# Kernel optimization log

Measured on AMD Instinct MI355X. Metric: run time of the kernel, lower is better.

Reference implementation:

```python
"""Hybrid decoder trunk: DEPTH layers of [adaLN-modulated RMSNorm -> parallel head groups
(short gated convolution mixer | chunked causal spatial-gating MLP) -> one output projection]
+ [adaLN-modulated RMSNorm -> SwiGLU FFN], then a final RMSNorm.

Inputs:
  x       (BATCH, SEQ, D_MODEL) float32   residual stream
  c       (BATCH, D_MODEL)      float32   per-sequence conditioning vector
  per-layer parameters stacked on a leading DEPTH axis.
Output:
  y       (BATCH, SEQ, D_MODEL) float32
"""
import jax, jax.numpy as jnp
from jax import lax
import numpy as np

D_MODEL = 1024
BATCH = 16
SEQ = 2048
DEPTH = 2

MIX_WIDTH = D_MODEL
CONV_WIDTH = MIX_WIDTH // 2
SGU_WIDTH = MIX_WIDTH - CONV_WIDTH
HEAD_DIM = 64
SGU_HEADS = SGU_WIDTH // HEAD_DIM
CONV_K = 3
CHUNK = 128
IN_COLS = 3 * CONV_WIDTH + 2 * SGU_WIDTH
D_FF = ((8 * D_MODEL // 3 + 255) // 256) * 256
N_MOD = 6
EPS = 1e-6


def rmsnorm(x, g):
    xf = x.astype(jnp.float32)
    xf = xf * lax.rsqrt(jnp.mean(xf * xf, axis=-1, keepdims=True) + EPS)
    return xf.astype(x.dtype) * g


def short_conv_mixer(bg, cg, h, conv_w):
    z = cg * h
    zp = jnp.pad(z, ((0, 0), (CONV_K - 1, 0), (0, 0)))
    s = z.shape[1]
    conv = sum(conv_w[k] * zp[:, k:k + s, :] for k in range(CONV_K))
    return bg * conv


def chunked_sgu_mixer(u, v, v_norm, w_s, b_s):
    bsz, s, _ = u.shape
    n_chunks = s // CHUNK
    v = rmsnorm(v, v_norm)
    vc = v.reshape(bsz, n_chunks, CHUNK, SGU_HEADS, HEAD_DIM)
    mask = jnp.tril(jnp.ones((CHUNK, CHUNK), dtype=w_s.dtype))
    ws = w_s * mask[None]
    mixed = jnp.einsum('hij,bcjhd->bcihd', ws, vc)
    mixed = mixed + jnp.transpose(b_s)[None, None, :, :, None]
    return u * mixed.reshape(bsz, s, SGU_WIDTH)


def setup_inputs(seed: int = 0) -> dict:
    key = jax.random.key(seed)
    ks = jax.random.split(key, 20)
    f32 = jnp.float32
    nrm = lambda k, shape, scale: jax.random.normal(k, shape, f32) * scale
    gain = lambda k, shape: 1.0 + 0.02 * jax.random.normal(k, shape, f32)
    return {
        "x": nrm(ks[0], (BATCH, SEQ, D_MODEL), 1.0),
        "c": nrm(ks[1], (BATCH, D_MODEL), 1.0),
        "w_mod": nrm(ks[2], (DEPTH, D_MODEL, N_MOD * D_MODEL), D_MODEL ** -0.5),
        "b_mod": nrm(ks[3], (DEPTH, N_MOD * D_MODEL), 0.01),
        "norm_mix": gain(ks[4], (DEPTH, D_MODEL)),
        "w_in": nrm(ks[5], (DEPTH, D_MODEL, IN_COLS), D_MODEL ** -0.5),
        "conv_w": nrm(ks[6], (DEPTH, CONV_K, CONV_WIDTH), CONV_K ** -0.5),
        "v_norm": gain(ks[7], (DEPTH, SGU_WIDTH)),
        "w_s": nrm(ks[8], (DEPTH, SGU_HEADS, CHUNK, CHUNK), CHUNK ** -0.5),
        "b_s": gain(ks[9], (DEPTH, SGU_HEADS, CHUNK)),
        "out_norm_a": gain(ks[10], (DEPTH, CONV_WIDTH)),
        "out_norm_b": gain(ks[11], (DEPTH, SGU_WIDTH)),
        "w_out": nrm(ks[12], (DEPTH, MIX_WIDTH, D_MODEL), MIX_WIDTH ** -0.5),
        "norm_ffn": gain(ks[13], (DEPTH, D_MODEL)),
        "w_up": nrm(ks[14], (DEPTH, D_MODEL, 2 * D_FF), D_MODEL ** -0.5),
        "w_down": nrm(ks[15], (DEPTH, D_FF, D_MODEL), D_FF ** -0.5),
        "norm_final": gain(ks[16], (D_MODEL,)),
    }


def reference(x, c, w_mod, b_mod, norm_mix, w_in, conv_w, v_norm, w_s, b_s,
              out_norm_a, out_norm_b, w_out, norm_ffn, w_up, w_down, norm_final):
    c_act = jax.nn.silu(c)
    for l in range(DEPTH):
        mod = c_act @ w_mod[l] + b_mod[l]
        sh_m, sc_m, g_m, sh_f, sc_f, g_f = [m[:, None, :] for m in jnp.split(mod, N_MOD, axis=-1)]

        h = rmsnorm(x, norm_mix[l]) * (1.0 + sc_m) + sh_m
        proj = h @ w_in[l]
        bg, cg, hc, u, v = jnp.split(
            proj, np.cumsum([CONV_WIDTH, CONV_WIDTH, CONV_WIDTH, SGU_WIDTH])[:4].tolist(), axis=-1)
        y_a = short_conv_mixer(bg, cg, hc, conv_w[l])
        y_b = chunked_sgu_mixer(jax.nn.gelu(u), jax.nn.gelu(v), v_norm[l], w_s[l], b_s[l])
        y_mix = jnp.concatenate([rmsnorm(y_a, out_norm_a[l]), rmsnorm(y_b, out_norm_b[l])], axis=-1)
        x = x + g_m * (y_mix @ w_out[l])

        h = rmsnorm(x, norm_ffn[l]) * (1.0 + sc_f) + sh_f
        gate, up = jnp.split(h @ w_up[l], 2, axis=-1)
        x = x + g_f * ((jax.nn.silu(gate) * up) @ w_down[l])

    return rmsnorm(x, norm_final)
```

## Files before the change

### kernel.hip

```cpp
#include <hip/hip_runtime.h>
#include <hip/hip_cooperative_groups.h>
#include <cstdio>
#include <cstdint>
namespace cg = cooperative_groups;
#define MK_PER_PHASE 0
#define PROBE_MASK 0
#define PROBE_LAYER 0
namespace pg8 {
#define PG8_LAS __attribute__((address_space(3)))
typedef unsigned short bf16_t;
typedef short bf16x8 __attribute__((ext_vector_type(8)));
typedef float f32x4 __attribute__((ext_vector_type(4)));
typedef unsigned u32x4 __attribute__((ext_vector_type(4)));
constexpr int BM = 256, BK = 64, HALF = 128, HTB = HALF * BK * 2  , STAGE_BYTES = 8 * HTB, NXCD = 8, WGM = 4;

__host__ __device__ __forceinline__ int lds_byte(int r, int c) { const int st = (r >> 4) * 2 + (c >> 5), rr = r & 15, cc = c & 31, ob = rr * 64 + cc * 2; return st * 1024 + (ob ^ (((ob >> 9) & 1) << 5)); }
__host__ __device__ __forceinline__ void stage_rc(int b, int& R, int& C) { const int st = b / 1024, sb = b % 1024, swz = sb ^ (((sb >> 9) & 1) << 5); R = (st >> 1) * 16 + swz / 64; C = (st & 1) * 32 + (swz % 64) / 2; }
__host__ __device__ __forceinline__ int perm32(int rho) { const int n = rho >> 4, i = rho & 15; return 8 * (i >> 2) + 4 * n + (i & 3); }

struct Unit { int pm, pn; };
struct Gemm { const bf16_t* A; const bf16_t* Bt; int M, N, K; };

struct StaticOrder {
    int nM, nN, nwg, G, c;
// ... 182 lines not shown
#define PG8_LDA(dst, b, h) do { _Pragma("unroll") for (int m = 0; m < 4; ++m) _Pragma("unroll") for (int k = 0; k < 2; ++k) dst[m][k] = *(const PG8_LAS bf16x8*)(lds + PG8_SA(b, h) + aoff + m * 2048 + k * 1024); } while (0)
#define PG8_LDB(dst, b, h) do { _Pragma("unroll") for (int n = 0; n < 2; ++n) _Pragma("unroll") for (int k = 0; k < 2; ++k) dst[n][k] = *(const PG8_LAS bf16x8*)(lds + PG8_SB(b, h) + boff + n * 2048 + k * 1024); } while (0)
#define PG8_MMA(ai, bj, At, Bt) do { __builtin_amdgcn_s_setprio(1); _Pragma("unroll") for (int m = 0; m < 4; ++m) _Pragma("unroll") for (int n = 0; n < 2; ++n) _Pragma("unroll") for (int k = 0; k < 2; ++k) \
        acc[ai][bj][m][n] = __builtin_amdgcn_mfma_f32_16x16x32_bf16(Bt[n][k], At[m][k], acc[ai][bj][m][n], 0, 0, 0); __builtin_amdgcn_s_setprio(0); } while (0)
#define PG8_WAIT_V(n) asm volatile("s_waitcnt vmcnt(" #n ")" ::: "memory")
#define PG8_WAIT_L(n) asm volatile("s_waitcnt lgkmcnt(" #n ")" ::: "memory")
#define PG8_BAR __builtin_amdgcn_s_barrier()
#define PG8_SCHED __builtin_amdgcn_sched_barrier(0)
    Unit cur, nxt; int ui = 0;
    if (!S.next(0, cur)) return;
    f32x4 acc[2][2][4][2];
#pragma unroll
    for (int a = 0; a < 2; ++a)
#pragma unroll
        for (int b = 0; b < 2; ++b)
#pragma unroll
            for (int m = 0; m < 4; ++m)
#pragma unroll
                for (int n = 0; n < 2; ++n) acc[a][b][m][n] = (f32x4){0.f, 0.f, 0.f, 0.f};
    bf16x8 At[4][2], B0[2][2], B1[2][2];
    const char* cA = (const char*)g.A + (size_t)cur.pm * tstep; const char* cB = (const char*)g.Bt + (size_t)cur.pn * tstep;
    S.a_ready(cur);
    if constexpr (SP2) {
        PG8_STAGE(PG8_SB(0, 0), cB, voffB); PG8_STAGE(PG8_SB(0, 1), cB + hstep, voffB); PG8_STAGE(PG8_SA(0, 0), cA, voffA); PG8_STAGE(PG8_SA(0, 1), cA + hstep, voffA);
        if (wr == 1) PG8_BAR;
        PG8_WAIT_V(2); PG8_BAR;
        PG8_STAGE(PG8_SB(1, 0), cB + kstep, voffB); PG8_STAGE(PG8_SA(1, 0), cA + kstep, voffA); PG8_STAGE(PG8_SB(1, 1), cB + hstep + kstep, voffB);
        PG8_WAIT_V(6); PG8_BAR;
    } else {
        PG8_STAGE(PG8_SB(0, 0), cB, voffB); PG8_STAGE(PG8_SA(0, 0), cA, voffA); PG8_STAGE(PG8_SB(0, 1), cB + hstep, voffB); PG8_STAGE(PG8_SA(0, 1), cA + hstep, voffA);
        if (wr == 1) PG8_BAR;
        PG8_WAIT_V(4); PG8_BAR;
        PG8_STAGE(PG8_SB(1, 0), cB + kstep, voffB); PG8_STAGE(PG8_SA(1, 0), cA + kstep, voffA); PG8_STAGE(PG8_SB(1, 1), cB + hstep + kstep, voffB);
        PG8_WAIT_V(6); PG8_BAR;
    }
    for (;;) {
        const bool has_next = S.next(ui + 1, nxt);
        const char* nA = has_next ? (const char*)g.A + (size_t)nxt.pm * tstep : cA; const char* nB = has_next ? (const char*)g.Bt + (size_t)nxt.pn * tstep : cB;
        for (int t = 0; t < nt; t += 2) {
            const bool last = (t == nt - 2);
            const char* a1 = cA + (size_t)(t + 1) * kstep;
            const char* a2 = last ? nA : cA + (size_t)(t + 2) * kstep; const char* b2 = last ? nB : cB + (size_t)(t + 2) * kstep;
            const char* a3 = a2 + kstep; const char* b3 = b2 + kstep;
            if (last && has_next) S.a_ready(nxt);
            if constexpr (SP2) {
            PG8_LDB(B0, 0, 0); PG8_LDB(B1, 0, 1); PG8_SCHED; PG8_LDA(At, 0, 0); PG8_STAGE(PG8_SA(1, 1), a1 + hstep, voffA);
            PG8_WAIT_V(8); PG8_WAIT_L(0); PG8_BAR; PG8_MMA(0, 0, At, B0); PG8_MMA(0, 1, At, B1); PG8_BAR; PG8_SCHED;
            PG8_LDA(At, 0, 1); PG8_STAGE(PG8_SB(0, 0), b2, voffB); PG8_STAGE(PG8_SB(0, 1), b2 + hstep, voffB); PG8_STAGE(PG8_SA(0, 0), a2, voffA);
            PG8_WAIT_V(8); PG8_WAIT_L(0); PG8_BAR; PG8_MMA(1, 0, At, B0); PG8_MMA(1, 1, At, B1); PG8_BAR; PG8_SCHED;
            PG8_LDB(B0, 1, 0); PG8_LDB(B1, 1, 1); PG8_SCHED; PG8_LDA(At, 1, 0); PG8_STAGE(PG8_SA(0, 1), a2 + hstep, voffA);
            PG8_WAIT_V(8); PG8_WAIT_L(0); PG8_BAR; PG8_MMA(0, 0, At, B0); PG8_MMA(0, 1, At, B1); PG8_BAR; PG8_SCHED;
            PG8_LDA(At, 1, 1); PG8_STAGE(PG8_SB(1, 0), b3, voffB); PG8_STAGE(PG8_SB(1, 1), b3 + hstep, voffB); PG8_STAGE(PG8_SA(1, 0), a3, voffA);
            PG8_WAIT_V(8); PG8_WAIT_L(0); PG8_BAR; PG8_MMA(1, 0, At, B0); PG8_MMA(1, 1, At, B1); PG8_BAR; PG8_SCHED;
            } else {
            PG8_LDB(B0, 0, 0); PG8_SCHED; PG8_LDA(At, 0, 0); PG8_STAGE(PG8_SA(1, 1), a1 + hstep, voffA);
            PG8_WAIT_L(8); PG8_BAR; PG8_WAIT_L(0); PG8_MMA(0, 0, At, B0); PG8_BAR; PG8_SCHED;
            PG8_LDB(B1, 0, 1); PG8_STAGE(PG8_SB(0, 0), b2, voffB);
            PG8_BAR; PG8_WAIT_L(0); PG8_MMA(0, 1, At, B1); PG8_BAR;
            PG8_LDA(At, 0, 1); PG8_STAGE(PG8_SA(0, 0), a2, voffA);
            PG8_BAR; PG8_WAIT_L(0); PG8_MMA(1, 0, At, B0); PG8_BAR; PG8_SCHED;
            PG8_STAGE(PG8_SB(0, 1), b2 + hstep, voffB);
            PG8_WAIT_V(6); PG8_BAR; PG8_MMA(1, 1, At, B1); PG8_BAR;
            PG8_LDB(B0, 1, 0); PG8_SCHED; PG8_LDA(At, 1, 0); PG8_STAGE(PG8_SA(0, 1), a2 + hstep, voffA);
            PG8_WAIT_L(8); PG8_BAR; PG8_WAIT_L(0); PG8_MMA(0, 0, At, B0); PG8_BAR; PG8_SCHED;
            PG8_LDB(B1, 1, 1); PG8_STAGE(PG8_SB(1, 0), b3, voffB);
            PG8_BAR; PG8_WAIT_L(0); PG8_MMA(0, 1, At, B1); PG8_BAR;
            PG8_LDA(At, 1, 1); PG8_STAGE(PG8_SA(1, 0), a3, voffA);
            PG8_BAR; PG8_WAIT_L(0); PG8_MMA(1, 0, At, B0); PG8_BAR; PG8_SCHED;
            PG8_STAGE(PG8_SB(1, 1), b3 + hstep, voffB);
            PG8_WAIT_V(6); PG8_BAR; PG8_MMA(1, 1, At, B1); PG8_BAR;
            }
        }
        if constexpr (ALIGN_EPI) { if (wr == 0) PG8_BAR; }
        if constexpr (!Epi::AFTER_DRAIN) { E(acc, cur, wr, wc, fr, fq); S.done(cur); }
        if (!has_next) break;
#pragma unroll
        for (int a = 0; a < 2; ++a)
#pragma unroll
            for (int b = 0; b < 2; ++b)
#pragma unroll
                for (int m = 0; m < 4; ++m)
#pragma unroll
                    for (int n = 0; n < 2; ++n) acc[a][b][m][n] = (f32x4){0.f, 0.f, 0.f, 0.f};
        cur = nxt; cA = nA; cB = nB; ++ui;
        if constexpr (ALIGN_EPI) { if (wr == 1) PG8_BAR; }
    }
    PG8_WAIT_V(0);
    if constexpr (!ALIGN_EPI) { if (wr == 0) PG8_BAR; }
    PG8_BAR;
    if constexpr (Epi::AFTER_DRAIN) { E.fused(acc, cur, wr, wc, fr, fq, lds, wid, lane); S.done(cur); }
#undef PG8_SA
#undef PG8_SB
#undef PG8_STAGE
#undef PG8_LDA
#undef PG8_LDB
#undef PG8_MMA
#undef PG8_WAIT_V
#undef PG8_WAIT_L
#undef PG8_BAR
#undef PG8_SCHED
}
}

constexpr int DM = 1024, BATCH = 16, SEQ = 2048, M = BATCH * SEQ, DEPTH = 2, NIN = 2560, FF = 2816, NUP = 2 * FF, PROJW = 2048, NMOD = 6 * DM;
constexpr float EPS = 1e-6f;
constexpr int NWAVES = 8, NTHR = 512;
constexpr size_t MiB = 1u << 20;
constexpr size_t WS_WIN = 0, WS_WOUT = 10 * MiB, WS_WUP = 14 * MiB, WS_WDN = 36 * MiB, WS_WSB = 47 * MiB, WS_MOD = 48 * MiB, WS_CTL = 49 * MiB, CTL_BYTES = 16384;
constexpr size_t WS_H = 64 * MiB, WS_PROJ = 128 * MiB, WS_Y = 256 * MiB, WS_ACT = 128 * MiB  , WS_X1 = 320 * MiB, WS_END = 448 * MiB;
static_assert(WS_ACT + (size_t)M * FF * 2 <= WS_X1 && WS_PROJ + (size_t)M * PROJW * 2 <= WS_Y && WS_Y + (size_t)M * DM * 2 <= WS_X1, "ws map");
constexpr int VL_STRIDE = 68, VL_WAVE_BYTES = 128 * VL_STRIDE * 2, SSQV_OFF = 8 * VL_WAVE_BYTES, RSV_OFF = SSQV_OFF + 4096, SSQ2_OFF = RSV_OFF + 512, RSW_OFF = SSQ2_OFF + 4096  , LDS_BYTES = 152 * 1024, MISC_OFF = LDS_BYTES - 64;
static_assert(RSW_OFF + 4096 <= LDS_BYTES - 64, "lds map");

#define LAS __attribute__((address_space(3)))
typedef unsigned short bf16;
typedef unsigned v4u __attribute__((ext_vector_type(4)));
typedef unsigned v2u __attribute__((ext_vector_type(2)));
typedef float f32x4 __attribute__((ext_vector_type(4)));
typedef float f32x16 __attribute__((ext_vector_type(16)));
typedef short bf16x8 __attribute__((ext_vector_type(8)));
#define LDS_WAIT() asm volatile("s_waitcnt lgkmcnt(0)" ::: "memory")
__device__ __forceinline__ unsigned f2bf(float f) { unsigned u = __builtin_bit_cast(unsigned, f); return (u + 0x7fffu + ((u >> 16) & 1u)) >> 16; }
__device__ __forceinline__ unsigned pk2(float lo, float hi) { return f2bf(lo) | (f2bf(hi) << 16); }
__device__ __forceinline__ float bflo(unsigned w) { return __builtin_bit_cast(float, w << 16); }
__device__ __forceinline__ float bfhi(unsigned w) { return __builtin_bit_cast(float, w & 0xffff0000u); }
__device__ __forceinline__ float wave_sum(float v) {
#pragma unroll
    for (int o = 1; o < 64; o <<= 1) v += __shfl_xor(v, o);
    return v;
}

#define XB_TMO      128
#define XB_XCNT(j)  (256  + 64 * (j))
#define XB_XSUB(j)  (1280 + 64 * (j))
#define XB_XGEN(j)  (2304 + 64 * (j))
#define XB_TOP      3328
#define XB_TOPGEN   3392
#define XCD_BAR_WORDS 3456
#define XB_SPIN_CAP (1u << 18)

__device__ __forceinline__ unsigned xb_ld(unsigned* p)              { return __hip_atomic_load(p, __ATOMIC_RELAXED, __HIP_MEMORY_SCOPE_AGENT); }
__device__ __forceinline__ unsigned xb_add(unsigned* p, unsigned v) { return __hip_atomic_fetch_add(p, v, __ATOMIC_RELAXED, __HIP_MEMORY_SCOPE_AGENT); }
__device__ __forceinline__ unsigned xb_xcc_id() { return (unsigned)__builtin_amdgcn_s_getreg((3 << 11) | 20) & 0xFu; }
#define XB_SPIN(cond, bar) do { unsigned _sp = 0; while (cond) { __builtin_amdgcn_s_sleep(1); \
    if ((++_sp & 255u) == 0u) { if (xb_ld(&(bar)[XB_TMO])) break; if (_sp > XB_SPIN_CAP) { atomicAdd(&(bar)[XB_TMO], 1u); break; } } } } while (0)

struct XcdBarrier {
    unsigned* bar; unsigned x;
    volatile LAS unsigned* st;
};

__device__ __forceinline__ XcdBarrier xcd_barrier_post(unsigned* bar, volatile LAS unsigned* st) {
    XcdBarrier b; b.bar = bar; b.x = xb_xcc_id(); b.st = st;
    if (threadIdx.x == 0) (void)xb_add(&bar[XB_XCNT(b.x)], 1u);
    return b;
}
__device__ __forceinline__ void xcd_barrier_complete(unsigned* bar, unsigned x, unsigned& nloc, unsigned& nx) {
    const unsigned G = gridDim.x * gridDim.y * gridDim.z;
    unsigned sum, cnt, mine, sp = 0u;
    for (;;) {
        sum = 0u; cnt = 0u; mine = 0u;
#pragma unroll
        for (unsigned j = 0; j < 16; ++j) { const unsigned c = xb_ld(&bar[XB_XCNT(j)]); sum += c; cnt += (c > 0u) ? 1u : 0u; mine = (j == x) ? c : mine; }
        if (sum == G) break;
        __builtin_amdgcn_s_sleep(1);
        if ((++sp & 255u) == 0u) { if (xb_ld(&bar[XB_TMO])) break; if (sp > XB_SPIN_CAP) { atomicAdd(&bar[XB_TMO], 1u); break; } }
    }
    nloc = mine > 0u ? mine : 1u; nx = cnt > 0u ? cnt : 1u;
}

__device__ __forceinline__ void xcd_barrier(const XcdBarrier& b) {
    asm volatile("s_waitcnt vmcnt(0)" ::: "memory");
    __syncthreads();
    if (threadIdx.x == 0) {
        unsigned* bar = b.bar; unsigned bx = b.x; asm volatile("" : "+s"(bar), "+s"(bx));
        __builtin_amdgcn_s_waitcnt(0);
        unsigned nloc = b.st[0], nx = b.st[1];
        if (nloc == 0u) { xcd_barrier_complete(bar, bx, nloc, nx); b.st[0] = nloc; b.st[1] = nx; }
        const unsigned old = xb_add(&bar[XB_XSUB(bx)], 1u);
        const unsigned gen = old / nloc;
        if (old + 1u == (gen + 1u) * nloc) {
            __builtin_amdgcn_fence(__ATOMIC_RELEASE, "agent");
            asm volatile("s_waitcnt vmcnt(0)" ::: "memory");
            const unsigned og = xb_add(&bar[XB_TOP], 1u);
            const unsigned tg = og / nx;
            if (og + 1u == (tg + 1u) * nx) xb_add(&bar[XB_TOPGEN], 1u);
            else XB_SPIN(xb_ld(&bar[XB_TOPGEN]) == tg, bar);
            __builtin_amdgcn_fence(__ATOMIC_ACQUIRE, "agent");
            xb_add(&bar[XB_XGEN(bx)], 1u);
            asm volatile("s_waitcnt vmcnt(0)" ::: "memory");
        } else {
            XB_SPIN(xb_ld(&bar[XB_XGEN(bx)]) == gen, bar);
            __builtin_amdgcn_fence(__ATOMIC_ACQUIRE, "agent");
            asm volatile("s_waitcnt vmcnt(0)" ::: "memory");
        }
    }
    __syncthreads();
}

struct Params { const float* in[17]; float* out; unsigned char* ws; int ph_lo, ph_hi; };
enum { I_X = 0, I_C, I_WMOD, I_BMOD, I_NMIX, I_WIN, I_CONVW, I_VNORM, I_WS, I_BS, I_ONA, I_ONB, I_WOUT, I_NFFN, I_WUP, I_WDOWN, I_NFINAL };

template <int MAP> __device__ __forceinline__ int src_col(int r) {
    if (MAP == 1) { if (r < 512 || r >= 1536) return r; const int q = r - 512, j = q >> 8, h = (q >> 7) & 1, i = q & 127; return 512 + h * 512 + 128 * j + i; }
    if (MAP == 2) { const int j = r >> 8, h = (r >> 7) & 1, i = r & 127; return h * FF + 128 * j + i; }
    return r;
}
template <int MAP> __device__ __forceinline__ void transpose_item(const float* W, int K, int N, bf16* WT, LAS float* scr, int item, int lane) {
    const int nblk = N / 32, kb = item / nblk, nb = item % nblk, k0 = 64 * kb, r0 = 32 * nb, n0 = src_col<MAP>(r0);
    float tv[32];
#pragma unroll
    for (int i = 0; i < 32; ++i) tv[i] = __builtin_nontemporal_load(W + (size_t)(k0 + 2 * i + (lane >> 5)) * N + n0 + (lane & 31));
#pragma unroll
    for (int i = 0; i < 32; ++i) scr[(2 * i + (lane >> 5)) * 33 + (lane & 31)] = tv[i];
    LDS_WAIT(); asm volatile("" ::: "memory");
    const int c = lane & 7;
#pragma unroll
    for (int j = 0; j < 4; ++j) { const int n = (lane >> 3) + 8 * j; const LAS float* s = scr + (8 * c) * 33 + n;
        v4u o; o.x = pk2(s[0 * 33], s[1 * 33]); o.y = pk2(s[2 * 33], s[3 * 33]); o.z = pk2(s[4 * 33], s[5 * 33]); o.w = pk2(s[6 * 33], s[7 * 33]);
        *(v4u*)(WT + (size_t)(r0 + n) * K + k0 + 8 * c) = o; }
    LDS_WAIT(); asm volatile("" ::: "memory");
}

__device__ __forceinline__ void norm_phase(const float* X, const float* gamma, const float* modl, int sh_off, int sc_off, bf16* Hout, int gw, int NGW, int lane) {
    constexpr int NR = 2;
    f32x4 g[4];
#pragma unroll
    for (int j = 0; j < 4; ++j) g[j] = ((const f32x4*)gamma)[64 * j + lane];
    for (int m0 = gw * NR; m0 < M; m0 += NGW * NR) {
        f32x4 v[NR][4];
#pragma unroll
        for (int r = 0; r < NR; ++r)
#pragma unroll
            for (int j = 0; j < 4; ++j) v[r][j] = __builtin_nontemporal_load((const f32x4*)(X + (size_t)(m0 + r) * DM) + lane + 64 * j);
        const float* mb = modl + (size_t)(m0 >> 11) * NMOD;
        f32x4 sc[4], sh[4];
#pragma unroll
        for (int j = 0; j < 4; ++j) { sc[j] = ((const f32x4*)(mb + sc_off))[64 * j + lane] + 1.0f; sh[j] = ((const f32x4*)(mb + sh_off))[64 * j + lane]; }
#pragma unroll
        for (int r = 0; r < NR; ++r) {
            float s = 0.f;
#pragma unroll
            for (int j = 0; j < 4; ++j) s += (v[r][j].x * v[r][j].x + v[r][j].y * v[r][j].y) + (v[r][j].z * v[r][j].z + v[r][j].w * v[r][j].w);
            const float rs = 1.0f / sqrtf(wave_sum(s) * (1.f / DM) + EPS);
            unsigned long long* o8 = (unsigned long long*)(Hout + (size_t)(m0 + r) * DM) + lane;
#pragma unroll
            for (int j = 0; j < 4; ++j) { const f32x4 o = (v[r][j] * rs) * g[j] * sc[j] + sh[j];
                o8[64 * j] = (unsigned long long)pk2(o.x, o.y) | ((unsigned long long)pk2(o.z, o.w) << 32); }
        }
    }
}

__device__ __forceinline__ void norm_phase_b(const bf16* X, const float* gamma, const float* modl, int sh_off, int sc_off, bf16* Hout, int gw, int NGW, int lane) {
    constexpr int NR = 4;
    f32x4 g[2][2];
#pragma unroll
    for (int j = 0; j < 2; ++j) { g[j][0] = ((const f32x4*)gamma)[2 * (64 * j + lane)]; g[j][1] = ((const f32x4*)gamma)[2 * (64 * j + lane) + 1]; }
    for (int m0 = gw * NR; m0 < M; m0 += NGW * NR) {
        v4u w[NR][2];
#pragma unroll
        for (int r = 0; r < NR; ++r)
#pragma unroll
            for (int j = 0; j < 2; ++j) w[r][j] = ((const v4u*)(X + (size_t)(m0 + r) * DM) + lane)[64 * j];
        const float* mb = modl + (size_t)(m0 >> 11) * NMOD;
        f32x4 sc[2][2], sh[2][2];
#pragma unroll
        for (int j = 0; j < 2; ++j)
#pragma unroll
            for (int q = 0; q < 2; ++q) { sc[j][q] = ((const f32x4*)(mb + sc_off))[2 * (64 * j + lane) + q] + 1.0f; sh[j][q] = ((const f32x4*)(mb + sh_off))[2 * (64 * j + lane) + q]; }
#pragma unroll
        for (int r = 0; r < NR; ++r) {
            f32x4 v[2][2]; float s = 0.f;
#pragma unroll
            for (int j = 0; j < 2; ++j) { const v4u ww = w[r][j];
                v[j][0] = (f32x4){bflo(ww.x), bfhi(ww.x), bflo(ww.y), bfhi(ww.y)}; v[j][1] = (f32x4){bflo(ww.z), bfhi(ww.z), bflo(ww.w), bfhi(ww.w)};
#pragma unroll
                for (int q = 0; q < 2; ++q) s += (v[j][q].x * v[j][q].x + v[j][q].y * v[j][q].y) + (v[j][q].z * v[j][q].z + v[j][q].w * v[j][q].w); }
            const float rs = 1.0f / sqrtf(wave_sum(s) * (1.f / DM) + EPS);
            v4u* o16 = (v4u*)(Hout + (size_t)(m0 + r) * DM) + lane;
#pragma unroll
            for (int j = 0; j < 2; ++j) { f32x4 o[2];
#pragma unroll
                for (int q = 0; q < 2; ++q) o[q] = (v[j][q] * rs) * g[j][q] * sc[j][q] + sh[j][q];
                v4u ow; ow.x = pk2(o[0].x, o[0].y); ow.y = pk2(o[0].z, o[0].w); ow.z = pk2(o[1].x, o[1].y); ow.w = pk2(o[1].z, o[1].w);
                o16[64 * j] = ow; }
        }
    }
}

__device__ __forceinline__ void conv_phase(const bf16* PROJ, const float* convw, const float* ga, bf16* Y, int gw, int NGW, int lane) {
    float w0[8], w1[8], w2[8], gg[8];
#pragma unroll
    for (int e = 0; e < 8; ++e) { w0[e] = convw[8 * lane + e]; w1[e] = convw[512 + 8 * lane + e]; w2[e] = convw[1024 + 8 * lane + e]; gg[e] = ga[8 * lane + e]; }
    for (int run = gw; run < M / 16; run += NGW) {
        const int r0 = run * 16;
        float zm1[8], zm2[8];
        if ((r0 & (SEQ - 1)) == 0) {
#pragma unroll
            for (int e = 0; e < 8; ++e) { zm1[e] = 0.f; zm2[e] = 0.f; }
        } else {
            const v4u a = *(const v4u*)(PROJ + (size_t)(r0 - 1) * PROJW + 512 + 8 * lane), b = *(const v4u*)(PROJ + (size_t)(r0 - 2) * PROJW + 512 + 8 * lane);
            zm1[0] = bflo(a.x); zm1[1] = bfhi(a.x); zm1[2] = bflo(a.y); zm1[3] = bfhi(a.y); zm1[4] = bflo(a.z); zm1[5] = bfhi(a.z); zm1[6] = bflo(a.w); zm1[7] = bfhi(a.w);
            zm2[0] = bflo(b.x); zm2[1] = bfhi(b.x); zm2[2] = bflo(b.y); zm2[3] = bfhi(b.y); zm2[4] = bflo(b.z); zm2[5] = bfhi(b.z); zm2[6] = bflo(b.w); zm2[7] = bfhi(b.w);
        }
#pragma unroll 4
        for (int t = 0; t < 16; ++t) {
            const size_t row = (size_t)(r0 + t);
            const v4u zr = *(const v4u*)(PROJ + row * PROJW + 512 + 8 * lane), br = *(const v4u*)(PROJ + row * PROJW + 8 * lane);
            float zc[8], bg[8], ya[8];
            zc[0] = bflo(zr.x); zc[1] = bfhi(zr.x); zc[2] = bflo(zr.y); zc[3] = bfhi(zr.y); zc[4] = bflo(zr.z); zc[5] = bfhi(zr.z); zc[6] = bflo(zr.w); zc[7] = bfhi(zr.w);
            bg[0] = bflo(br.x); bg[1] = bfhi(br.x); bg[2] = bflo(br.y); bg[3] = bfhi(br.y); bg[4] = bflo(br.z); bg[5] = bfhi(br.z); bg[6] = bflo(br.w); bg[7] = bfhi(br.w);
            float s = 0.f;
#pragma unroll
            for (int e = 0; e < 8; ++e) { ya[e] = bg[e] * (w0[e] * zm2[e] + w1[e] * zm1[e] + w2[e] * zc[e]); s += ya[e] * ya[e]; zm2[e] = zm1[e]; zm1[e] = zc[e]; }
            const float rs = 1.0f / sqrtf(wave_sum(s) * (1.f / 512.f) + EPS);
            v4u o; o.x = pk2(ya[0] * rs * gg[0], ya[1] * rs * gg[1]); o.y = pk2(ya[2] * rs * gg[2], ya[3] * rs * gg[3]);
            o.z = pk2(ya[4] * rs * gg[4], ya[5] * rs * gg[5]); o.w = pk2(ya[6] * rs * gg[6], ya[7] * rs * gg[7]);
            *(v4u*)(Y + row * DM + 8 * lane) = o;
        }
    }
}

__device__ __forceinline__ void sgu_phase(LAS unsigned char* lds, const bf16* PROJp, const bf16* Wsb  , const float* vnorm, const float* bs, const float* gb, bf16* Yp,
                                          int tid, int wave, int lane) {
    const int h = wave;
    LAS bf16* VL = (LAS bf16*)(lds + h * VL_WAVE_BYTES);
    LAS float* SSQV = (LAS float*)(lds + SSQV_OFF);
    LAS float* RSV = (LAS float*)(lds + RSV_OFF);
    LAS float* SSQ2 = (LAS float*)(lds + SSQ2_OFF);
    const int r8 = lane >> 3, c8 = lane & 7, il = lane & 31, kg = lane >> 5;
    LAS float* const ssqv_w = SSQV + h * 128 + r8; LAS float* const rsv_r = RSV + r8; LAS bf16* const vl_rc = VL + r8 * VL_STRIDE + 8 * c8;
    LAS bf16* const vl_id = VL + il * VL_STRIDE + 4 * kg; LAS float* const ssq2_w = SSQ2 + h * 128 + il; LAS float* const rsw = (LAS float*)(lds + RSW_OFF) + h * 128;
    const unsigned voff_row = (unsigned)(r8 * PROJW + 8 * c8) * 2u;
    const unsigned voff_gu = (unsigned)(il * PROJW + 4 * kg) * 2u;
    const unsigned voff_w = (unsigned)(il * 128 + 8 * kg) * 2u;
    const unsigned voff_y = (unsigned)(r8 * DM + 8 * c8) * 2u;
    const char* const wbase = (const char*)(Wsb + (size_t)h * 128 * 128);
    const char* const vnb = (const char*)(vnorm + 64 * h);
    int item = blockIdx.x;
    if (item >= M / 128) return;
    for (;;) {
        const size_t t0 = (size_t)item * 128;
        v4u raw[16];
        { const char* vb = (const char*)(PROJp + t0 * PROJW + 1536 + 64 * h); unsigned vr = voff_row; asm volatile("" : "+v"(vr));
#pragma unroll
          for (int it = 0; it < 16; ++it) raw[it] = *(const v4u*)(vb + (size_t)it * (8 * PROJW * 2) + vr); }
#pragma unroll
        for (int it = 0; it < 16; ++it) {
            const v4u a = raw[it];
            float s = (bflo(a.x) * bflo(a.x) + bfhi(a.x) * bfhi(a.x)) + (bflo(a.y) * bflo(a.y) + bfhi(a.y) * bfhi(a.y)) + (bflo(a.z) * bflo(a.z) + bfhi(a.z) * bfhi(a.z)) + (bflo(a.w) * bflo(a.w) + bfhi(a.w) * bfhi(a.w));
            s += __shfl_xor(s, 1); s += __shfl_xor(s, 2); s += __shfl_xor(s, 4);
            if (c8 == 0) ssqv_w[8 * it] = s;
        }
        __syncthreads();
        if (tid < 128) { float s = 0.f;
#pragma unroll
            for (int w = 0; w < 8; ++w) s += SSQV[w * 128 + tid];
            RSV[tid] = 1.0f / sqrtf(s * (1.f / 512.f) + EPS); }
        __syncthreads();
#pragma unroll
        for (int it = 0; it < 16; ++it) {
            const float r = rsv_r[8 * it]; const v4u a = raw[it];
            v2u lo, hi; lo.x = pk2(bflo(a.x) * r, bfhi(a.x) * r); lo.y = pk2(bflo(a.y) * r, bfhi(a.y) * r); hi.x = pk2(bflo(a.z) * r, bfhi(a.z) * r); hi.y = pk2(bflo(a.w) * r, bfhi(a.w) * r);
            *(LAS v2u*)(vl_rc + it * 8 * VL_STRIDE) = lo; *(LAS v2u*)(vl_rc + it * 8 * VL_STRIDE + 4) = hi;
        }
        const int nitem = item + (int)gridDim.x; const bool has_next = nitem < M / 128;
        LDS_WAIT(); asm volatile("" ::: "memory");
        bf16x8 vf[8][2];
#pragma unroll
        for (int ks = 0; ks < 8; ++ks)
#pragma unroll
            for (int nb = 0; nb < 2; ++nb)
#pragma unroll
                for (int e = 0; e < 8; ++e) vf[ks][nb][e] = (short)VL[(16 * ks + 8 * kg + e) * VL_STRIDE + 32 * nb + il];
        LDS_WAIT(); asm volatile("" ::: "memory");
#pragma unroll
        for (int mb = 0; mb < 4; ++mb) {
            const int i = 32 * mb + il;
            const char* gub = (const char*)(PROJp + (t0 + 32 * mb) * PROJW + 1024 + 64 * h); unsigned vg = voff_gu, vw = voff_w, vv = (unsigned)(16 * kg); asm volatile("" : "+v"(vg), "+v"(vw), "+v"(vv));
            v2u gu[2][4];
#pragma unroll
            for (int nb = 0; nb < 2; ++nb)
#pragma unroll
                for (int blk = 0; blk < 4; ++blk) gu[nb][blk] = *(const v2u*)(gub + vg + (32 * nb + 8 * blk) * 2);
            f32x16 acc[2];
#pragma unroll
            for (int nb = 0; nb < 2; ++nb)
#pragma unroll
                for (int r = 0; r < 16; ++r) acc[nb][r] = 0.f;
            const char* wb = wbase + (size_t)(32 * mb) * 128 * 2;
#pragma unroll
            for (int ks = 0; ks < 2 * (mb + 1); ++ks) {
                const bf16x8 wf = *(const bf16x8*)(wb + vw + ks * 32);
                acc[0] = __builtin_amdgcn_mfma_f32_32x32x16_bf16(vf[ks][0], wf, acc[0], 0, 0, 0);
                acc[1] = __builtin_amdgcn_mfma_f32_32x32x16_bf16(vf[ks][1], wf, acc[1], 0, 0, 0);
            }
            const float bsv = bs[h * 128 + i];
            float ss = 0.f;
#pragma unroll
            for (int nb = 0; nb < 2; ++nb)
#pragma unroll
                for (int blk = 0; blk < 4; ++blk) {
                    const f32x4 vn = *(const f32x4*)(vnb + vv + (32 * nb + 8 * blk) * 4);
                    const float y0 = bflo(gu[nb][blk].x) * (acc[nb][4 * blk + 0] * vn.x + bsv), y1 = bfhi(gu[nb][blk].x) * (acc[nb][4 * blk + 1] * vn.y + bsv);
                    const float y2 = bflo(gu[nb][blk].y) * (acc[nb][4 * blk + 2] * vn.z + bsv), y3 = bfhi(gu[nb][blk].y) * (acc[nb][4 * blk + 3] * vn.w + bsv);
                    ss += (y0 * y0 + y1 * y1) + (y2 * y2 + y3 * y3);
                    v2u o; o.x = pk2(y0, y1); o.y = pk2(y2, y3);
                    *(LAS v2u*)(vl_id + 32 * mb * VL_STRIDE + 32 * nb + 8 * blk) = o;
                }
            ss += __shfl_xor(ss, 32);
            if (kg == 0) ssq2_w[32 * mb] = ss;
            asm volatile("" ::: "memory");
        }
        __syncthreads();
        const f32x4 g0 = *(const f32x4*)(gb + 64 * h + 8 * c8), g1 = *(const f32x4*)(gb + 64 * h + 8 * c8 + 4);
        float ta = 0.f, tb = 0.f;
#pragma unroll
        for (int w = 0; w < 8; ++w) { ta += SSQ2[w * 128 + lane]; tb += SSQ2[w * 128 + 64 + lane]; }
        rsw[lane] = 1.0f / sqrtf(ta * (1.f / 512.f) + EPS); rsw[64 + lane] = 1.0f / sqrtf(tb * (1.f / 512.f) + EPS);
        LDS_WAIT(); asm volatile("" ::: "memory");
        char* const yb = (char*)(Yp + t0 * DM + 512 + 64 * h); unsigned vy = voff_y; asm volatile("" : "+v"(vy));
#pragma unroll
        for (int it = 0; it < 16; ++it) {
            const float rs = (rsw + r8)[8 * it];
            const v2u lo = *(const LAS v2u*)(vl_rc + it * 8 * VL_STRIDE), hi = *(const LAS v2u*)(vl_rc + it * 8 * VL_STRIDE + 4);
            v4u o; o.x = pk2(bflo(lo.x) * rs * g0.x, bfhi(lo.x) * rs * g0.y); o.y = pk2(bflo(lo.y) * rs * g0.z, bfhi(lo.y) * rs * g0.w);
            o.z = pk2(bflo(hi.x) * rs * g1.x, bfhi(hi.x) * rs * g1.y); o.w = pk2(bflo(hi.y) * rs * g1.z, bfhi(hi.y) * rs * g1.w);
            *(v4u*)(yb + (size_t)it * (8 * DM * 2) + vy) = o;
            if ((it & 3) == 3) asm volatile("" ::: "memory");
        }
        if (!has_next) break;
        item = nitem;
    }
}

constexpr int NPHASE = 16;
__global__ void __launch_bounds__(NTHR, 2) fwd_megakernel(Params p) {
    extern __shared__ __attribute__((aligned(16))) unsigned char lds_raw[];
    LAS unsigned char* lds = (LAS unsigned char*)lds_raw;
    const int G = gridDim.x, NGW = G * NWAVES;
#define LANE_IDS() int tid_l = threadIdx.x; asm volatile("" : "+v"(tid_l)); const int tid = tid_l, lane = tid & 63, wave = __builtin_amdgcn_readfirstlane(tid >> 6), gw = blockIdx.x * NWAVES + wave; (void)lane; (void)gw; (void)tid; KARG_BASE()
    typedef const __attribute__((address_space(4))) unsigned long long* kargp_t;
#define KARG_BASE() kargp_t ka_ = (kargp_t)__builtin_amdgcn_kernarg_segment_ptr(); asm volatile("" : "+s"(ka_)); unsigned char* const ws = (unsigned char*)ka_[18]; (void)ws
#define PIN(i) ((const float*)ka_[i])
#define POUT ((float*)ka_[17])
#define MOD ((float*)(ws + WS_MOD))
#define H ((bf16*)(ws + WS_H))
#define PROJ ((bf16*)(ws + WS_PROJ))
#define Y ((bf16*)(ws + WS_Y))
#define ACT ((bf16*)(ws + WS_ACT))
#define X1 ((bf16*)(ws + WS_X1))
#ifdef DIAG_ONLY
#define IN(k) (((k) == DIAG_ONLY))
#else
#define IN(k) (true)
#endif
    if (threadIdx.x < 16) ((LAS unsigned*)(lds + MISC_OFF))[threadIdx.x] = 0u;
    __syncthreads();
    XcdBarrier bar; { KARG_BASE(); bar = xcd_barrier_post((unsigned*)(ws + WS_CTL), (volatile LAS unsigned*)(lds + MISC_OFF)); }
#ifndef PROBE_MASK
#define PROBE_MASK 0
#endif
#define REPS(k) for (int rep_ = 0; rep_ <= ((PROBE_MASK >> (k)) & 1); ++rep_)
#define REP_BAR() do { if (rep_) xcd_barrier(bar); } while (0)
#define SEAM(k) do { if (IN(k) && IN((k) + 1)) xcd_barrier(bar); } while (0)

    if (IN(0)) REPS(0) {
        REP_BAR();
        LANE_IDS();
        LAS float* scr = (LAS float*)(lds + wave * 16384);
        constexpr int I_IN = 16 * (NIN / 32), I_OUT = 16 * (DM / 32), I_UP = 16 * (NUP / 32), I_DN = (FF / 64) * (DM / 32), I_L = I_IN + I_OUT + I_UP + I_DN;
        for (int it = gw; it < DEPTH * I_L; it += NGW) {
            const int l = it / I_L; int r = it % I_L;
            if (r < I_IN) { transpose_item<1>(PIN(I_WIN) + (size_t)l * DM * NIN, DM, NIN, (bf16*)(ws + WS_WIN) + (size_t)l * NIN * DM, scr, r, lane); continue; } r -= I_IN;
            if (r < I_OUT) { transpose_item<0>(PIN(I_WOUT) + (size_t)l * DM * DM, DM, DM, (bf16*)(ws + WS_WOUT) + (size_t)l * DM * DM, scr, r, lane); continue; } r -= I_OUT;
            if (r < I_UP) { transpose_item<2>(PIN(I_WUP) + (size_t)l * DM * NUP, DM, NUP, (bf16*)(ws + WS_WUP) + (size_t)l * NUP * DM, scr, r, lane); continue; } r -= I_UP;
            transpose_item<0>(PIN(I_WDOWN) + (size_t)l * FF * DM, FF, DM, (bf16*)(ws + WS_WDN) + (size_t)l * DM * FF, scr, r, lane);
        }
        { bf16* Wsb = (bf16*)(ws + WS_WSB); const float* wsrc = PIN(I_WS);
          for (int e = blockIdx.x * NTHR + tid; e < DEPTH * 8 * 128 * 128; e += G * NTHR) { const int j = e & 127, i = (e >> 7) & 127; Wsb[e] = (bf16)(j <= i ? f2bf(wsrc[e]) : 0u); } }
        __syncthreads();
        for (int item = blockIdx.x; item < DEPTH * (NMOD / 64); item += G) {
            const int l = item / (NMOD / 64), col0 = (item % (NMOD / 64)) * 64;
            LAS float* cact = (LAS float*)lds;
            LAS float* red = (LAS float*)(lds + 65536);
            for (int idx = tid; idx < BATCH * DM; idx += NTHR) { const int b = idx >> 10, k = idx & 1023; const float cv = PIN(I_C)[idx]; cact[k * 16 + b] = cv / (1.0f + expf(-cv)); }
            __syncthreads();
            float a[16];
#pragma unroll
            for (int b = 0; b < 16; ++b) a[b] = 0.f;
            const float* wp = PIN(I_WMOD) + (size_t)l * DM * NMOD + (size_t)(wave * 128) * NMOD + col0 + lane;
            for (int k0 = 0; k0 < 128; k0 += 32) {
            float wv32[32];
#pragma unroll
            for (int kk = 0; kk < 32; ++kk) wv32[kk] = __builtin_nontemporal_load(wp + (size_t)(k0 + kk) * NMOD);
#pragma unroll
            for (int kk = 0; kk < 32; ++kk) { const int k = k0 + kk;
                const float wv = wv32[kk];
                const LAS f32x4* cr = (const LAS f32x4*)(cact + (wave * 128 + k) * 16);
                const f32x4 c0 = cr[0], c1 = cr[1], c2 = cr[2], c3 = cr[3];
                a[0] += c0.x * wv; a[1] += c0.y * wv; a[2] += c0.z * wv; a[3] += c0.w * wv; a[4] += c1.x * wv; a[5] += c1.y * wv; a[6] += c1.z * wv; a[7] += c1.w * wv;
                a[8] += c2.x * wv; a[9] += c2.y * wv; a[10] += c2.z * wv; a[11] += c2.w * wv; a[12] += c3.x * wv; a[13] += c3.y * wv; a[14] += c3.z * wv; a[15] += c3.w * wv;
            }
            }
#pragma unroll
            for (int b = 0; b < 16; ++b) red[(wave * 16 + b) * 64 + lane] = a[b];
            __syncthreads();
            for (int o = tid; o < 16 * 64; o += NTHR) { const int b = o >> 6, cc = o & 63; float s = PIN(I_BMOD)[l * NMOD + col0 + cc];
#pragma unroll
                for (int w = 0; w < 8; ++w) s += red[(w * 16 + b) * 64 + cc];
                MOD[((size_t)l * BATCH + b) * NMOD + col0 + cc] = s; }
            __syncthreads();
        }
    }
    SEAM(0);

#ifndef PROBE_LAYER
#define PROBE_LAYER 0
#endif
    for (int li = 0; li < DEPTH + PROBE_LAYER; ++li) {
        const int l = (li <= PROBE_LAYER) ? 0 : li - PROBE_LAYER;
        const int P = 1 + 7 * l;
#define modl (MOD + (size_t)l * BATCH * NMOD)
        if (IN(P + 0)) REPS(P + 0) { REP_BAR(); LANE_IDS(); if (l == 0) norm_phase(PIN(I_X), PIN(I_NMIX) + l * DM, modl, 0 * DM, 1 * DM, H, gw, NGW, lane); else norm_phase_b(X1, PIN(I_NMIX) + l * DM, modl, 0 * DM, 1 * DM, H, gw, NGW, lane); }
        SEAM(P + 0);
        if (IN(P + 1)) REPS(P + 1) {
            REP_BAR();
            KARG_BASE();
            pg8::Gemm g{H, (const bf16*)(ws + WS_WIN) + (size_t)l * NIN * DM, M, NIN, DM}; pg8::StaticOrder S; S.init(M, NIN, G, (int)blockIdx.x);
            pg8::EpiProj E{PROJ};
            pg8::gemm_phase<pg8::EpiProj, pg8::StaticOrder, true, true>(lds, g, S, E);
        }
        SEAM(P + 1);
        if (IN(P + 2)) REPS(P + 2) {
            REP_BAR();
            LANE_IDS();
            sgu_phase(lds, PROJ, (const bf16*)(ws + WS_WSB) + (size_t)l * 8 * 128 * 128, PIN(I_VNORM) + l * 512, PIN(I_BS) + l * 8 * 128, PIN(I_ONB) + l * 512, Y, tid, wave, lane);
            conv_phase(PROJ, PIN(I_CONVW) + l * 3 * 512, PIN(I_ONA) + l * 512, Y, gw, NGW, lane);
        }
        SEAM(P + 2);
        if (IN(P + 3)) REPS(P + 3) {
            REP_BAR();
            KARG_BASE();
            pg8::Gemm g{Y, (const bf16*)(ws + WS_WOUT) + (size_t)l * DM * DM, M, DM, DM}; pg8::StaticOrder S; S.init(M, DM, G, (int)blockIdx.x);
            if (l == 0) { pg8::EpiResB<true> E{PIN(I_X), X1, modl + 2 * DM, NMOD}; pg8::gemm_phase<pg8::EpiResB<true>, pg8::StaticOrder, true, true>(lds, g, S, E); }
            else { pg8::EpiResB<false> E{X1, X1, modl + 2 * DM, NMOD}; pg8::gemm_phase<pg8::EpiResB<false>, pg8::StaticOrder, true, true>(lds, g, S, E); }
        }
        SEAM(P + 3);
        if (IN(P + 4)) REPS(P + 4) { REP_BAR(); LANE_IDS(); norm_phase_b(X1, PIN(I_NFFN) + l * DM, modl, 3 * DM, 4 * DM, H, gw, NGW, lane); }
        SEAM(P + 4);
        if (IN(P + 5)) REPS(P + 5) {
            REP_BAR();
            KARG_BASE();
            pg8::Gemm g{H, (const bf16*)(ws + WS_WUP) + (size_t)l * NUP * DM, M, NUP, DM}; pg8::StaticOrder S; S.init(M, NUP, G, (int)blockIdx.x);
            pg8::EpiSwiGLU E{ACT, FF};
            pg8::gemm_phase<pg8::EpiSwiGLU, pg8::StaticOrder, true, true>(lds, g, S, E);
        }
        SEAM(P + 5);
        if (IN(P + 6)) REPS(P + 6) {
            REP_BAR();
            KARG_BASE();
            pg8::Gemm g{ACT, (const bf16*)(ws + WS_WDN) + (size_t)l * DM * FF, M, DM, FF}; pg8::StaticOrder S; S.init(M, DM, G, (int)blockIdx.x);
            pg8::EpiResB<false> E{X1, X1, modl + 5 * DM, NMOD};
            pg8::gemm_phase<pg8::EpiResB<false>, pg8::StaticOrder, true, true>(lds, g, S, E);
        }
        SEAM(P + 6);
    }
    if (IN(15)) {
        LANE_IDS();
        constexpr int NR = 4;
        f32x4 g[2][2];
#pragma unroll
        for (int j = 0; j < 2; ++j) { g[j][0] = ((const f32x4*)PIN(I_NFINAL))[2 * (64 * j + lane)]; g[j][1] = ((const f32x4*)PIN(I_NFINAL))[2 * (64 * j + lane) + 1]; }
        for (int m0 = gw * NR; m0 < M; m0 += NGW * NR) {
            v4u w[NR][2];
#pragma unroll
            for (int r = 0; r < NR; ++r)
#pragma unroll
                for (int j = 0; j < 2; ++j) w[r][j] = ((const v4u*)(X1 + (size_t)(m0 + r) * DM) + lane)[64 * j];
#pragma unroll
            for (int r = 0; r < NR; ++r) {
                f32x4 v[2][2]; float s = 0.f;
#pragma unroll
                for (int j = 0; j < 2; ++j) { const v4u ww = w[r][j];
                    v[j][0] = (f32x4){bflo(ww.x), bfhi(ww.x), bflo(ww.y), bfhi(ww.y)}; v[j][1] = (f32x4){bflo(ww.z), bfhi(ww.z), bflo(ww.w), bfhi(ww.w)};
#pragma unroll
                    for (int q = 0; q < 2; ++q) s += (v[j][q].x * v[j][q].x + v[j][q].y * v[j][q].y) + (v[j][q].z * v[j][q].z + v[j][q].w * v[j][q].w); }
                const float rs = 1.0f / sqrtf(wave_sum(s) * (1.f / DM) + EPS);
                f32x4* orow = (f32x4*)(POUT + (size_t)(m0 + r) * DM);
#pragma unroll
                for (int j = 0; j < 2; ++j)
#pragma unroll
                    for (int q = 0; q < 2; ++q) __builtin_nontemporal_store((v[j][q] * rs) * g[j][q], orow + 2 * (64 * j + lane) + q);
            }
        }
    }
#undef IN
#undef SEAM
}

#undef MOD
#undef H
#undef PROJ
#undef Y
#undef ACT
#undef X1
#undef modl
#undef xin
extern "C" void kernel_launch(void* const* d_in, const int* in_sizes, int n_in, void* d_out, int out_size, void* d_ws, size_t ws_size, hipStream_t stream) {
    static int grid = 0;
    if (grid == 0) {
        if (n_in != 17 || in_sizes[0] != M * DM || out_size != M * DM || ws_size < WS_END) { fprintf(stderr, "kernel_launch: unexpected shapes (n_in %d, in0 %d, out %d, ws %zu); nothing launched\n", n_in, n_in > 0 ? in_sizes[0] : -1, out_size, ws_size); grid = -1; return; }
        int dev = 0, cus = 0, per_cu = 0;
        hipGetDevice(&dev); hipDeviceGetAttribute(&cus, hipDeviceAttributeMultiprocessorCount, dev);
        if (hipFuncSetAttribute((const void*)fwd_megakernel, hipFuncAttributeMaxDynamicSharedMemorySize, LDS_BYTES) != hipSuccess) { fprintf(stderr, "kernel_launch: hipFuncSetAttribute failed\n"); grid = -1; return; }
        if (hipOccupancyMaxActiveBlocksPerMultiprocessor(&per_cu, (const void*)fwd_megakernel, NTHR, LDS_BYTES) != hipSuccess || per_cu < 1) { fprintf(stderr, "kernel_launch: occupancy query says %d blocks per CU; nothing launched\n", per_cu); (void)hipGetLastError(); grid = -1; return; }
        grid = cus * (per_cu > 1 ? 1 : per_cu);
    }
    if (grid < 0) return;
    if (hipMemsetAsync((char*)d_ws + WS_CTL, 0, CTL_BYTES, stream) != hipSuccess) { fprintf(stderr, "kernel_launch: hipMemsetAsync failed\n"); return; }
    Params p{};
    for (int i = 0; i < 17; ++i) p.in[i] = (const float*)d_in[i];
    p.out = (float*)d_out; p.ws = (unsigned char*)d_ws;
    p.ph_lo = 0; p.ph_hi = NPHASE;
    void* args[] = {&p};
    hipError_t e = hipLaunchCooperativeKernel((const void*)fwd_megakernel, dim3(grid), dim3(NTHR), args, LDS_BYTES, stream);
    if (e != hipSuccess) fprintf(stderr, "cooperative launch failed: %s (grid %d)\n", hipGetErrorString(e), grid);
}
```

Baseline: 1.713 ms.

## Partition rows per XCD and replace grid barriers with XCD-local barriers

Records each block's rank within its XCD and, when the grid is 256 blocks spread as 32 per XCD over 8 XCDs, assigns each XCD a contiguous eighth of the rows. Norm, conv and SGU phases then work only on that XCD's row range, and GEMM tile assignment uses a virtual block id, so every phase only depends on data produced on the same XCD. This lets the inter-phase seams use a cheaper XCD-local barrier instead of a full cross-XCD grid barrier. The risk is that correctness depends on the GEMM static order really mapping each virtual block to tiles in its own row range; if any phase reads rows written by another XCD, the local barrier would be a race. It falls back to the global barrier when the layout check fails.

```diff
diff --git a/kernel.hip b/kernel.hip
--- a/kernel.hip
+++ b/kernel.hip
@@ -358,7 +358,7 @@
 
 __device__ __forceinline__ XcdBarrier xcd_barrier_post(unsigned* bar, volatile LAS unsigned* st) {
     XcdBarrier b; b.bar = bar; b.x = xb_xcc_id(); b.st = st;
-    if (threadIdx.x == 0) (void)xb_add(&bar[XB_XCNT(b.x)], 1u);
+    if (threadIdx.x == 0) st[2] = xb_add(&bar[XB_XCNT(b.x)], 1u);
     return b;
 }
 __device__ __forceinline__ void xcd_barrier_complete(unsigned* bar, unsigned x, unsigned& nloc, unsigned& nx) {
@@ -404,6 +404,24 @@
     __syncthreads();
 }
 
+
+__device__ __forceinline__ void xcd_barrier_local(const XcdBarrier& b) {
+    asm volatile("s_waitcnt vmcnt(0)" ::: "memory");
+    __syncthreads();
+    if (threadIdx.x == 0) {
+        unsigned* bar = b.bar; unsigned bx = b.x; asm volatile("" : "+s"(bar), "+s"(bx));
+        __builtin_amdgcn_s_waitcnt(0);
+        const unsigned nloc = b.st[0];
+        const unsigned old = xb_add(&bar[XB_XSUB(bx)], 1u);
+        const unsigned gen = old / nloc;
+        if (old + 1u == (gen + 1u) * nloc) xb_add(&bar[XB_XGEN(bx)], 1u);
+        else XB_SPIN(xb_ld(&bar[XB_XGEN(bx)]) == gen, bar);
+        __builtin_amdgcn_fence(__ATOMIC_ACQUIRE, "agent");
+        asm volatile("s_waitcnt vmcnt(0)" ::: "memory");
+    }
+    __syncthreads();
+}
+
 struct Params { const float* in[17]; float* out; unsigned char* ws; int ph_lo, ph_hi; };
 enum { I_X = 0, I_C, I_WMOD, I_BMOD, I_NMIX, I_WIN, I_CONVW, I_VNORM, I_WS, I_BS, I_ONA, I_ONB, I_WOUT, I_NFFN, I_WUP, I_WDOWN, I_NFINAL };
 
@@ -428,12 +446,12 @@
     LDS_WAIT(); asm volatile("" ::: "memory");
 }
 
-__device__ __forceinline__ void norm_phase(const float* X, const float* gamma, const float* modl, int sh_off, int sc_off, bf16* Hout, int gw, int NGW, int lane) {
+__device__ __forceinline__ void norm_phase(const float* X, const float* gamma, const float* modl, int sh_off, int sc_off, bf16* Hout, int lw, int LW, int rbase, int rspan, int lane) {
     constexpr int NR = 2;
     f32x4 g[4];
 #pragma unroll
     for (int j = 0; j < 4; ++j) g[j] = ((const f32x4*)gamma)[64 * j + lane];
-    for (int m0 = gw * NR; m0 < M; m0 += NGW * NR) {
+    for (int u0 = lw * NR; u0 < rspan; u0 += LW * NR) { const int m0 = rbase + u0;
         f32x4 v[NR][4];
 #pragma unroll
         for (int r = 0; r < NR; ++r)
@@ -457,12 +475,12 @@
     }
 }
 
-__device__ __forceinline__ void norm_phase_b(const bf16* X, const float* gamma, const float* modl, int sh_off, int sc_off, bf16* Hout, int gw, int NGW, int lane) {
+__device__ __forceinline__ void norm_phase_b(const bf16* X, const float* gamma, const float* modl, int sh_off, int sc_off, bf16* Hout, int lw, int LW, int rbase, int rspan, int lane) {
     constexpr int NR = 4;
     f32x4 g[2][2];
 #pragma unroll
     for (int j = 0; j < 2; ++j) { g[j][0] = ((const f32x4*)gamma)[2 * (64 * j + lane)]; g[j][1] = ((const f32x4*)gamma)[2 * (64 * j + lane) + 1]; }
-    for (int m0 = gw * NR; m0 < M; m0 += NGW * NR) {
+    for (int u0 = lw * NR; u0 < rspan; u0 += LW * NR) { const int m0 = rbase + u0;
         v4u w[NR][2];
 #pragma unroll
         for (int r = 0; r < NR; ++r)
@@ -494,12 +512,12 @@
     }
 }
 
-__device__ __forceinline__ void conv_phase(const bf16* PROJ, const float* convw, const float* ga, bf16* Y, int gw, int NGW, int lane) {
+__device__ __forceinline__ void conv_phase(const bf16* PROJ, const float* convw, const float* ga, bf16* Y, int lw, int LW, int rbase, int rspan, int lane) {
     float w0[8], w1[8], w2[8], gg[8];
 #pragma unroll
     for (int e = 0; e < 8; ++e) { w0[e] = convw[8 * lane + e]; w1[e] = convw[512 + 8 * lane + e]; w2[e] = convw[1024 + 8 * lane + e]; gg[e] = ga[8 * lane + e]; }
-    for (int run = gw; run < M / 16; run += NGW) {
-        const int r0 = run * 16;
+    for (int u0 = lw * 16; u0 < rspan; u0 += LW * 16) {
+        const int r0 = rbase + u0;
         float zm1[8], zm2[8];
         if ((r0 & (SEQ - 1)) == 0) {
 #pragma unroll
@@ -528,7 +546,7 @@
 }
 
 __device__ __forceinline__ void sgu_phase(LAS unsigned char* lds, const bf16* PROJp, const bf16* Wsb  , const float* vnorm, const float* bs, const float* gb, bf16* Yp,
-                                          int tid, int wave, int lane) {
+                                          int item0, int item_stride, int item_end, int tid, int wave, int lane) {
     const int h = wave;
     LAS bf16* VL = (LAS bf16*)(lds + h * VL_WAVE_BYTES);
     LAS float* SSQV = (LAS float*)(lds + SSQV_OFF);
@@ -543,8 +561,8 @@
     const unsigned voff_y = (unsigned)(r8 * DM + 8 * c8) * 2u;
     const char* const wbase = (const char*)(Wsb + (size_t)h * 128 * 128);
     const char* const vnb = (const char*)(vnorm + 64 * h);
-    int item = blockIdx.x;
-    if (item >= M / 128) return;
+    int item = item0;
+    if (item >= item_end) return;
     for (;;) {
         const size_t t0 = (size_t)item * 128;
         v4u raw[16];
@@ -570,7 +588,7 @@
             v2u lo, hi; lo.x = pk2(bflo(a.x) * r, bfhi(a.x) * r); lo.y = pk2(bflo(a.y) * r, bfhi(a.y) * r); hi.x = pk2(bflo(a.z) * r, bfhi(a.z) * r); hi.y = pk2(bflo(a.w) * r, bfhi(a.w) * r);
             *(LAS v2u*)(vl_rc + it * 8 * VL_STRIDE) = lo; *(LAS v2u*)(vl_rc + it * 8 * VL_STRIDE + 4) = hi;
         }
-        const int nitem = item + (int)gridDim.x; const bool has_next = nitem < M / 128;
+        const int nitem = item + item_stride; const bool has_next = nitem < item_end;
         LDS_WAIT(); asm volatile("" ::: "memory");
         bf16x8 vf[8][2];
 #pragma unroll
@@ -719,7 +737,17 @@
             __syncthreads();
         }
     }
-    SEAM(0);
+    xcd_barrier(bar);
+    const unsigned cx_ = bar.x, cn_ = ((volatile LAS unsigned*)(lds + MISC_OFF))[0], cnx_ = ((volatile LAS unsigned*)(lds + MISC_OFF))[1], cr_ = ((volatile LAS unsigned*)(lds + MISC_OFF))[2];
+    bool xlocal = (G == 256) && (cn_ == 32u) && (cnx_ == 8u) && (cx_ < 8u) && (cr_ < 32u);
+    { KARG_BASE(); unsigned* cw = (unsigned*)(ws + WS_CTL);
+#pragma unroll
+      for (int j = 0; j < 8; ++j) xlocal = xlocal && (__builtin_amdgcn_readfirstlane((int)xb_ld(&cw[XB_XCNT(j)])) == 32); }
+    const int vblk = xlocal ? (int)(cr_ * 8u + cx_) : (int)blockIdx.x;
+    const int rbase = xlocal ? (int)cx_ * (M / 8) : 0, rspan = xlocal ? M / 8 : M;
+    const int lblk = xlocal ? (int)cr_ : (int)blockIdx.x, LWAVES = xlocal ? 32 * NWAVES : NGW;
+#undef SEAM
+#define SEAM(k) do { if (xlocal) xcd_barrier_local(bar); else xcd_barrier(bar); } while (0)
 
 #ifndef PROBE_LAYER
 #define PROBE_LAYER 0
@@ -728,12 +756,12 @@
         const int l = (li <= PROBE_LAYER) ? 0 : li - PROBE_LAYER;
         const int P = 1 + 7 * l;
 #define modl (MOD + (size_t)l * BATCH * NMOD)
-        if (IN(P + 0)) REPS(P + 0) { REP_BAR(); LANE_IDS(); if (l == 0) norm_phase(PIN(I_X), PIN(I_NMIX) + l * DM, modl, 0 * DM, 1 * DM, H, gw, NGW, lane); else norm_phase_b(X1, PIN(I_NMIX) + l * DM, modl, 0 * DM, 1 * DM, H, gw, NGW, lane); }
+        if (IN(P + 0)) REPS(P + 0) { REP_BAR(); LANE_IDS(); if (l == 0) norm_phase(PIN(I_X), PIN(I_NMIX) + l * DM, modl, 0 * DM, 1 * DM, H, lblk * NWAVES + wave, LWAVES, rbase, rspan, lane); else norm_phase_b(X1, PIN(I_NMIX) + l * DM, modl, 0 * DM, 1 * DM, H, lblk * NWAVES + wave, LWAVES, rbase, rspan, lane); }
         SEAM(P + 0);
         if (IN(P + 1)) REPS(P + 1) {
             REP_BAR();
             KARG_BASE();
-            pg8::Gemm g{H, (const bf16*)(ws + WS_WIN) + (size_t)l * NIN * DM, M, NIN, DM}; pg8::StaticOrder S; S.init(M, NIN, G, (int)blockIdx.x);
+            pg8::Gemm g{H, (const bf16*)(ws + WS_WIN) + (size_t)l * NIN * DM, M, NIN, DM}; pg8::StaticOrder S; S.init(M, NIN, G, vblk);
             pg8::EpiProj E{PROJ};
             pg8::gemm_phase<pg8::EpiProj, pg8::StaticOrder, true, true>(lds, g, S, E);
         }
@@ -741,24 +769,24 @@
         if (IN(P + 2)) REPS(P + 2) {
             REP_BAR();
             LANE_IDS();
-            sgu_phase(lds, PROJ, (const bf16*)(ws + WS_WSB) + (size_t)l * 8 * 128 * 128, PIN(I_VNORM) + l * 512, PIN(I_BS) + l * 8 * 128, PIN(I_ONB) + l * 512, Y, tid, wave, lane);
-            conv_phase(PROJ, PIN(I_CONVW) + l * 3 * 512, PIN(I_ONA) + l * 512, Y, gw, NGW, lane);
+            sgu_phase(lds, PROJ, (const bf16*)(ws + WS_WSB) + (size_t)l * 8 * 128 * 128, PIN(I_VNORM) + l * 512, PIN(I_BS) + l * 8 * 128, PIN(I_ONB) + l * 512, Y, rbase / 128 + lblk, LWAVES / NWAVES, (rbase + rspan) / 128, tid, wave, lane);
+            conv_phase(PROJ, PIN(I_CONVW) + l * 3 * 512, PIN(I_ONA) + l * 512, Y, lblk * NWAVES + wave, LWAVES, rbase, rspan, lane);
         }
         SEAM(P + 2);
         if (IN(P + 3)) REPS(P + 3) {
             REP_BAR();
             KARG_BASE();
-            pg8::Gemm g{Y, (const bf16*)(ws + WS_WOUT) + (size_t)l * DM * DM, M, DM, DM}; pg8::StaticOrder S; S.init(M, DM, G, (int)blockIdx.x);
+            pg8::Gemm g{Y, (const bf16*)(ws + WS_WOUT) + (size_t)l * DM * DM, M, DM, DM}; pg8::StaticOrder S; S.init(M, DM, G, vblk);
             if (l == 0) { pg8::EpiResB<true> E{PIN(I_X), X1, modl + 2 * DM, NMOD}; pg8::gemm_phase<pg8::EpiResB<true>, pg8::StaticOrder, true, true>(lds, g, S, E); }
             else { pg8::EpiResB<false> E{X1, X1, modl + 2 * DM, NMOD}; pg8::gemm_phase<pg8::EpiResB<false>, pg8::StaticOrder, true, true>(lds, g, S, E); }
         }
         SEAM(P + 3);
-        if (IN(P + 4)) REPS(P + 4) { REP_BAR(); LANE_IDS(); norm_phase_b(X1, PIN(I_NFFN) + l * DM, modl, 3 * DM, 4 * DM, H, gw, NGW, lane); }
+        if (IN(P + 4)) REPS(P + 4) { REP_BAR(); LANE_IDS(); norm_phase_b(X1, PIN(I_NFFN) + l * DM, modl, 3 * DM, 4 * DM, H, lblk * NWAVES + wave, LWAVES, rbase, rspan, lane); }
         SEAM(P + 4);
         if (IN(P + 5)) REPS(P + 5) {
             REP_BAR();
             KARG_BASE();
-            pg8::Gemm g{H, (const bf16*)(ws + WS_WUP) + (size_t)l * NUP * DM, M, NUP, DM}; pg8::StaticOrder S; S.init(M, NUP, G, (int)blockIdx.x);
+            pg8::Gemm g{H, (const bf16*)(ws + WS_WUP) + (size_t)l * NUP * DM, M, NUP, DM}; pg8::StaticOrder S; S.init(M, NUP, G, vblk);
             pg8::EpiSwiGLU E{ACT, FF};
             pg8::gemm_phase<pg8::EpiSwiGLU, pg8::StaticOrder, true, true>(lds, g, S, E);
         }
@@ -766,7 +794,7 @@
         if (IN(P + 6)) REPS(P + 6) {
             REP_BAR();
             KARG_BASE();
-            pg8::Gemm g{ACT, (const bf16*)(ws + WS_WDN) + (size_t)l * DM * FF, M, DM, FF}; pg8::StaticOrder S; S.init(M, DM, G, (int)blockIdx.x);
+            pg8::Gemm g{ACT, (const bf16*)(ws + WS_WDN) + (size_t)l * DM * FF, M, DM, FF}; pg8::StaticOrder S; S.init(M, DM, G, vblk);
             pg8::EpiResB<false> E{X1, X1, modl + 5 * DM, NMOD};
             pg8::gemm_phase<pg8::EpiResB<false>, pg8::StaticOrder, true, true>(lds, g, S, E);
         }
@@ -778,7 +806,8 @@
         f32x4 g[2][2];
 #pragma unroll
         for (int j = 0; j < 2; ++j) { g[j][0] = ((const f32x4*)PIN(I_NFINAL))[2 * (64 * j + lane)]; g[j][1] = ((const f32x4*)PIN(I_NFINAL))[2 * (64 * j + lane) + 1]; }
-        for (int m0 = gw * NR; m0 < M; m0 += NGW * NR) {
+        const int lw = lblk * NWAVES + wave, LW = LWAVES;
+        for (int u0 = lw * NR; u0 < rspan; u0 += LW * NR) { const int m0 = rbase + u0;
             v4u w[NR][2];
 #pragma unroll
             for (int r = 0; r < NR; ++r)
```

After: 1.637 ms. -4.4%, faster.
